# Kernel tuning notes

Measured on AMD Instinct MI355X. Metric: run time of the kernel, lower is better.

Reference implementation:

```python
"""Hybrid bidirectional encoder layer (Hymba-style parallel head groups), one shared weight set applied to two request groups.

Per layer (sandwich RMSNorm + adaLN shift/scale/gate from a per-sequence conditioning vector c):
  x <- x + 1/2 * gate1 * RMSNorm_post(SwiGLU_1(mod(RMSNorm_pre(x))))
  x <- x + gate2 * RMSNorm_post(W_out [PoolMixer(z_pool) | BiRWKV7(z_rwkv)]),  z = mod(RMSNorm_pre(x)) @ W_in
  x <- x + 1/2 * gate3 * RMSNorm_post(SwiGLU_2(mod(RMSNorm_pre(x))))
Inputs: x_prompt (BATCH, SEQ, D_MODEL), x_sample (DEC_BATCH, DEC_SEQ, D_MODEL),
        c_prompt (BATCH, D_MODEL), c_sample (DEC_BATCH, D_MODEL), weights with leading DEPTH axis.
Outputs: (y_prompt (BATCH, SEQ, D_MODEL), y_sample (DEC_BATCH, DEC_SEQ, D_MODEL)).
"""
import jax, jax.numpy as jnp
from jax import lax

D_MODEL = 1024
BATCH = 8
SEQ = 4096
DEPTH = 1
DEC_BATCH = 8
DEC_SEQ = 8192

D_POOL = D_MODEL // 2
D_RWKV = D_MODEL - D_POOL
POOL_WINDOWS = (2, 4, 8, 16)
N_POOL_GROUPS = len(POOL_WINDOWS)
POOL_GROUP = D_POOL // N_POOL_GROUPS
HEAD_DIM = 64
N_HEADS = D_RWKV // HEAD_DIM
R_DECAY = 64
R_AAA = 64
R_GATE = 160
N_DIR = 2
D_FF = 2816
P_RWKV = 3 * D_RWKV + N_DIR * R_DECAY + N_DIR * R_AAA + R_GATE
P_IN = D_POOL + P_RWKV
N_MOD = 9
RMS_EPS = 1e-6
GN_EPS = 64e-5
L2_EPS = 1e-12


def rmsnorm(x, g):
    x32 = x.astype(jnp.float32)
    y = x32 * lax.rsqrt(jnp.mean(x32 * x32, axis=-1, keepdims=True) + RMS_EPS) * g.astype(jnp.float32)
    return y.astype(x.dtype)


def modulate(h, shift, scale):
    return h * (1 + scale) + shift


def swiglu(h, w1, w3, w2):
    return (jax.nn.silu(h @ w1) * (h @ w3)) @ w2


def token_shift(z, mu):
    prev = jnp.pad(z[:, :-1], ((0, 0), (1, 0), (0, 0)))
    nxt = jnp.pad(z[:, 1:], ((0, 0), (0, 1), (0, 0)))
    return z + (0.5 * (prev + nxt) - z) * mu


def pool_mixer(z, pool_w, pool_scale):
    B, T, _ = z.shape
    z = z.astype(jnp.float32)
    cs = jnp.concatenate([jnp.zeros((B, 1, D_POOL), jnp.float32), jnp.cumsum(z, axis=1)], axis=1)
    t = jnp.arange(T)
    outs = []
    for gi, win in enumerate(POOL_WINDOWS):
        sl = slice(gi * POOL_GROUP, (gi + 1) * POOL_GROUP)
        lo = jnp.clip(t - win // 2, 0, T)
        hi = jnp.clip(t + win // 2, 0, T)
        csg = cs[..., sl]
        wsum = jnp.take(csg, hi, axis=1) - jnp.take(csg, lo, axis=1)
        count = (hi - lo).astype(jnp.float32)[None, :, None]
        outs.append(wsum / count - z[..., sl])
    p = jnp.stack(outs, axis=2)
    p = jnp.einsum('btgc,gcd->btgd', p, pool_w.astype(jnp.float32))
    return p.reshape(B, T, D_POOL) * pool_scale.astype(jnp.float32)


def wkv_scan(r, decay, k, v, kk, a, reverse):
    B, T, H, N = r.shape
    xs = tuple(jnp.moveaxis(t_, 1, 0) for t_ in (r, decay, k, v, -kk, kk * a))

    def step(S, inp):
        r_t, w_t, k_t, v_t, na_t, b_t = inp
        sa = jnp.einsum('bhvk,bhk->bhv', S, na_t)
        S = S * w_t[:, :, None, :] + sa[..., None] * b_t[:, :, None, :] + v_t[..., None] * k_t[:, :, None, :]
        y = jnp.einsum('bhvk,bhk->bhv', S, r_t)
        return S, y

    S0 = jnp.zeros((B, H, N, N), jnp.float32)
    _, y = lax.scan(step, S0, xs, reverse=reverse)
    return jnp.moveaxis(y, 0, 1)


def rwkv7_mixer(z, w0, w2, a0, a2, g2, k_k, k_a, r_k, lnx_g, lnx_b):
    B, T, _ = z.shape
    f32 = jnp.float32
    z = z.astype(f32)
    hd = lambda t_: t_.reshape(t_.shape[:-1] + (N_HEADS, HEAD_DIM))
    r = hd(z[..., 0:D_RWKV])
    k = hd(z[..., D_RWKV:2 * D_RWKV])
    v = hd(z[..., 2 * D_RWKV:3 * D_RWKV])
    o = 3 * D_RWKV
    zw = (z[..., o:o + R_DECAY], z[..., o + R_DECAY:o + 2 * R_DECAY])
    o += 2 * R_DECAY
    za = (z[..., o:o + R_AAA], z[..., o + R_AAA:o + 2 * R_AAA])
    o += 2 * R_AAA
    zg = z[..., o:o + R_GATE]
    kkh = hd(k_k.astype(f32))
    kah = hd(k_a.astype(f32))
    rkh = hd(r_k.astype(f32))
    kk = k * kkh
    kk = kk / jnp.maximum(jnp.sqrt(jnp.sum(kk * kk, axis=-1, keepdims=True)), L2_EPS)
    ys = []
    bonus = []
    for d in range(N_DIR):
        w_log = -jax.nn.softplus(-(w0[d].astype(f32) + jnp.tanh(zw[d]) @ w2[d].astype(f32))) - 0.5
        decay = hd(jnp.exp(-jnp.exp(w_log)))
        a = hd(jax.nn.sigmoid(a0[d].astype(f32) + za[d] @ a2[d].astype(f32)))
        k_d = k * (1 + (a - 1) * kah)
        ys.append(wkv_scan(r, decay, k_d, v, kk, a, reverse=(d == 1)))
        bonus.append(jnp.sum(r * k_d * rkh, axis=-1, keepdims=True) * v)
    y = ys[0] + ys[1]
    mean = jnp.mean(y, axis=-1, keepdims=True)
    var = jnp.mean(jnp.square(y - mean), axis=-1, keepdims=True)
    y = (y - mean) * lax.rsqrt(var + GN_EPS) * hd(lnx_g.astype(f32)) + hd(lnx_b.astype(f32))
    g = jax.nn.sigmoid(zg) @ g2.astype(f32)
    return (y + bonus[0] + bonus[1]).reshape(B, T, D_RWKV) * g


def encoder_layer(x, c, ada_w, ada_b, n1_pre, n1_post, f1_w1, f1_w3, f1_w2,
                  nm_pre, nm_post, w_in, shift_mu, pool_w, pool_scale,
                  w0, w2, a0, a2, g2, k_k, k_a, r_k, lnx_g, lnx_b, w_out,
                  n2_pre, n2_post, f2_w1, f2_w3, f2_w2):
    B = x.shape[0]
    mod = (jax.nn.silu(c) @ ada_w + ada_b).reshape(B, N_MOD, D_MODEL)[:, :, None, :]
    h = modulate(rmsnorm(x, n1_pre), mod[:, 0], mod[:, 1])
    x = x + 0.5 * mod[:, 2] * rmsnorm(swiglu(h, f1_w1, f1_w3, f1_w2), n1_post)
    h = modulate(rmsnorm(x, nm_pre), mod[:, 3], mod[:, 4])
    z = h @ w_in
    zp = z[..., :D_POOL]
    zr = token_shift(z[..., D_POOL:], shift_mu)
    m = jnp.concatenate([pool_mixer(zp, pool_w, pool_scale),
                         rwkv7_mixer(zr, w0, w2, a0, a2, g2, k_k, k_a, r_k, lnx_g, lnx_b)], axis=-1)
    m = m.astype(x.dtype) @ w_out
    x = x + mod[:, 5] * rmsnorm(m, nm_post)
    h = modulate(rmsnorm(x, n2_pre), mod[:, 6], mod[:, 7])
    x = x + 0.5 * mod[:, 8] * rmsnorm(swiglu(h, f2_w1, f2_w3, f2_w2), n2_post)
    return x


def encoder_trunk(x, c, params):
    for i in range(DEPTH):
        x = encoder_layer(x, c, *[p[i] for p in params])
    return x


def setup_inputs(seed: int = 0) -> dict:
    key = jax.random.key(seed)
    ks = iter(jax.random.split(key, 48))
    f32 = jnp.float32
    nrm = lambda shape, scale: scale * jax.random.normal(next(ks), shape, f32)
    L, D, F = DEPTH, D_MODEL, D_FF
    return {
        "x_prompt": nrm((BATCH, SEQ, D), 1.0),
        "x_sample": nrm((DEC_BATCH, DEC_SEQ, D), 1.0),
        "c_prompt": nrm((BATCH, D), 1.0),
        "c_sample": nrm((DEC_BATCH, D), 1.0),
        "ada_w": nrm((L, D, N_MOD * D), 0.5 * D ** -0.5),
        "ada_b": nrm((L, N_MOD * D), 0.01),
        "n1_pre": 1.0 + nrm((L, D), 0.05),
        "n1_post": 1.0 + nrm((L, D), 0.05),
        "f1_w1": nrm((L, D, F), D ** -0.5),
        "f1_w3": nrm((L, D, F), D ** -0.5),
        "f1_w2": nrm((L, F, D), F ** -0.5),
        "nm_pre": 1.0 + nrm((L, D), 0.05),
        "nm_post": 1.0 + nrm((L, D), 0.05),
        "w_in": nrm((L, D, P_IN), D ** -0.5),
        "shift_mu": jax.random.uniform(next(ks), (L, P_RWKV), f32),
        "pool_w": nrm((L, N_POOL_GROUPS, POOL_GROUP, POOL_GROUP), POOL_GROUP ** -0.5),
        "pool_scale": 1.0 + nrm((L, D_POOL), 0.1),
        "w0": -1.0 + nrm((L, N_DIR, D_RWKV), 0.5),
        "w2": nrm((L, N_DIR, R_DECAY, D_RWKV), R_DECAY ** -0.5),
        "a0": nrm((L, N_DIR, D_RWKV), 0.5),
        "a2": nrm((L, N_DIR, R_AAA, D_RWKV), 0.5 * R_AAA ** -0.5),
        "g2": nrm((L, R_GATE, D_RWKV), R_GATE ** -0.5),
        "k_k": 0.85 + nrm((L, D_RWKV), 0.05),
        "k_a": 1.0 + nrm((L, D_RWKV), 0.05),
        "r_k": nrm((L, D_RWKV), 0.5),
        "lnx_g": 1.0 + nrm((L, D_RWKV), 0.05),
        "lnx_b": nrm((L, D_RWKV), 0.01),
        "w_out": nrm((L, D, D), D ** -0.5),
        "n2_pre": 1.0 + nrm((L, D), 0.05),
        "n2_post": 1.0 + nrm((L, D), 0.05),
        "f2_w1": nrm((L, D, F), D ** -0.5),
        "f2_w3": nrm((L, D, F), D ** -0.5),
        "f2_w2": nrm((L, F, D), F ** -0.5),
    }


def reference(x_prompt, x_sample, c_prompt, c_sample, ada_w, ada_b, n1_pre, n1_post, f1_w1, f1_w3, f1_w2,
              nm_pre, nm_post, w_in, shift_mu, pool_w, pool_scale,
              w0, w2, a0, a2, g2, k_k, k_a, r_k, lnx_g, lnx_b, w_out,
              n2_pre, n2_post, f2_w1, f2_w3, f2_w2):
    params = (ada_w, ada_b, n1_pre, n1_post, f1_w1, f1_w3, f1_w2,
              nm_pre, nm_post, w_in, shift_mu, pool_w, pool_scale,
              w0, w2, a0, a2, g2, k_k, k_a, r_k, lnx_g, lnx_b, w_out,
              n2_pre, n2_post, f2_w1, f2_w3, f2_w2)
    y_prompt = encoder_trunk(x_prompt, c_prompt, params)
    y_sample = encoder_trunk(x_sample, c_sample, params)
    return (y_prompt, y_sample)
```

## Files before the change

### kernel.hip

```cpp
#include <hip/hip_runtime.h>
#include <hip/hip_cooperative_groups.h>
#include <cstdio>
namespace cg = cooperative_groups;

#ifndef ONE_LAUNCH
#define ONE_LAUNCH 1
#endif

typedef unsigned short bf16_t;
typedef short bf16x8 __attribute__((ext_vector_type(8)));
typedef float f32x4 __attribute__((ext_vector_type(4)));
typedef float f32x2 __attribute__((ext_vector_type(2)));
#define LAS __attribute__((address_space(3)))

constexpr int D = 1024, FF = 2816, NTOK = 98304, NPROMPT = 32768, ZLD = 2560, PINW = 2464;
constexpr int NTHR = 512;
constexpr int SMEM_BYTES = 162048;

struct Params {
  const float *x_prompt, *x_sample, *c_prompt, *c_sample, *ada_w, *ada_b, *n1_pre, *n1_post, *f1_w1, *f1_w3, *f1_w2,
      *nm_pre, *nm_post, *w_in, *shift_mu, *pool_w, *pool_scale, *w0, *w2, *a0, *a2, *g2, *k_k, *k_a, *r_k, *lnx_g, *lnx_b,
      *w_out, *n2_pre, *n2_post, *f2_w1, *f2_w3, *f2_w2;
  float* out;
  char* ws;
};
#define PREF const __attribute__((address_space(4))) Params&
constexpr size_t al256(size_t b) { return (b + 255) & ~(size_t)255; }
constexpr size_t OFF_W13A = 0;
constexpr size_t OFF_W13B = OFF_W13A + al256((size_t)2 * FF * D * 2);
constexpr size_t OFF_W2A = OFF_W13B + al256((size_t)2 * FF * D * 2);
constexpr size_t OFF_W2B = OFF_W2A + al256((size_t)D * FF * 2);
constexpr size_t OFF_WINT = OFF_W2B + al256((size_t)D * FF * 2);
constexpr size_t OFF_WOUTT = OFF_WINT + al256((size_t)ZLD * D * 2);
constexpr size_t OFF_MOD = OFF_WOUTT + al256((size_t)D * D * 2);
constexpr size_t OFF_SBON = OFF_MOD + al256((size_t)16 * 9216 * 4);
constexpr size_t OFF_RH = OFF_SBON + al256((size_t)NTOK * 16 * 4);
constexpr size_t OFF_RY = OFF_RH + al256((size_t)NTOK * D * 2);
constexpr size_t OFF_RU = OFF_RY + al256((size_t)NTOK * D * 2);
constexpr size_t WS_NEED = OFF_RU + al256((size_t)NTOK * FF * 2);
#define P_W13A ((bf16_t*)(p.ws + OFF_W13A))
#define P_W13B ((bf16_t*)(p.ws + OFF_W13B))
#define P_W2A ((bf16_t*)(p.ws + OFF_W2A))
#define P_W2B ((bf16_t*)(p.ws + OFF_W2B))
#define P_WINT ((bf16_t*)(p.ws + OFF_WINT))
#define P_WOUTT ((bf16_t*)(p.ws + OFF_WOUTT))
#define P_MOD ((float*)(p.ws + OFF_MOD))
#define P_SBON ((float*)(p.ws + OFF_SBON))
#define P_RH ((bf16_t*)(p.ws + OFF_RH))
#define P_RY ((bf16_t*)(p.ws + OFF_RY))
#define P_RU ((bf16_t*)(p.ws + OFF_RU))

typedef __bf16 bf16x2_t __attribute__((ext_vector_type(2)));
__device__ __forceinline__ unsigned cvt_pk_bf16(float lo, float hi) {
  f32x2 v = {lo, hi};
  bf16x2_t b = __builtin_convertvector(v, bf16x2_t);
  return __builtin_bit_cast(unsigned, b);
}
__device__ __forceinline__ float bf_lo(unsigned u) { return __uint_as_float(u << 16); }
__device__ __forceinline__ float bf_hi(unsigned u) { return __uint_as_float(u & 0xffff0000u); }
__device__ __forceinline__ float bf2f(bf16_t b) { return __uint_as_float(((unsigned)b) << 16); }
__device__ __forceinline__ void unpack8(uint4 v, float* o) {
  o[0] = bf_lo(v.x); o[1] = bf_hi(v.x); o[2] = bf_lo(v.y); o[3] = bf_hi(v.y);
  o[4] = bf_lo(v.z); o[5] = bf_hi(v.z); o[6] = bf_lo(v.w); o[7] = bf_hi(v.w);
}
__device__ __forceinline__ uint4 pack8(const float* o) {
  uint4 v; v.x = cvt_pk_bf16(o[0], o[1]); v.y = cvt_pk_bf16(o[2], o[3]); v.z = cvt_pk_bf16(o[4], o[5]); v.w = cvt_pk_bf16(o[6], o[7]);
  return v;
}
__device__ __forceinline__ float sigmoidf_(float x) { return __builtin_amdgcn_rcpf(1.f + __expf(-x)); }
template <int CTRL> __device__ __forceinline__ float dpp_f(float x) {
  return __int_as_float(__builtin_amdgcn_update_dpp(0, __float_as_int(x), CTRL, 0xf, 0xf, false));
}
__device__ __forceinline__ float row16_sum(float x) {
  x += dpp_f<0x128>(x); x += dpp_f<0x124>(x); x += dpp_f<0x122>(x); x += dpp_f<0x121>(x);
  return x;
}
template <class T> __device__ __forceinline__ T sel(bool c, T a, T b) { return c ? a : b; }
__device__ __forceinline__ int opaque_tid_w(int wid) {
  int l;
  asm volatile("v_mbcnt_lo_u32_b32 %0, -1, 0\n\tv_mbcnt_hi_u32_b32 %0, -1, %0" : "=v"(l));
  return wid * 64 + l;
}
#define opaque_tid() opaque_tid_w(wid_u)
// ... 342 lines not shown
#undef SA
#undef SB
#undef STG
#undef LDA
#undef LDB
#undef MMA
}

__device__ __forceinline__ void load_shift16(const bf16_t* __restrict__ z, int row, int t, int T, int col, const float* __restrict__ mu, float* o) {
  const bf16_t* pz = z + (size_t)row * ZLD + col;
  uint4 c0 = *(const uint4*)pz, c1 = *(const uint4*)(pz + 8);
  uint4 p0 = make_uint4(0, 0, 0, 0), p1 = p0, n0 = p0, n1 = p0;
  if (t > 0) { p0 = *(const uint4*)(pz - ZLD); p1 = *(const uint4*)(pz - ZLD + 8); }
  if (t < T - 1) { n0 = *(const uint4*)(pz + ZLD); n1 = *(const uint4*)(pz + ZLD + 8); }
  float c[16], pv[16], nx[16];
  unpack8(c0, c); unpack8(c1, c + 8); unpack8(p0, pv); unpack8(p1, pv + 8); unpack8(n0, nx); unpack8(n1, nx + 8);
#pragma unroll
  for (int q = 0; q < 16; ++q) o[q] = c[q] + (0.5f * (pv[q] + nx[q]) - c[q]) * mu[col - 512 + q];
}
__device__ __forceinline__ void load_shift8(const bf16_t* __restrict__ z, int row, int t, int T, int col, const float* __restrict__ mu, float* o) {
  const bf16_t* pz = z + (size_t)row * ZLD + col;
  uint4 c0 = *(const uint4*)pz;
  uint4 p0 = make_uint4(0, 0, 0, 0), n0 = p0;
  if (t > 0) p0 = *(const uint4*)(pz - ZLD);
  if (t < T - 1) n0 = *(const uint4*)(pz + ZLD);
  float c[8], pv[8], nx[8];
  unpack8(c0, c); unpack8(p0, pv); unpack8(n0, nx);
#pragma unroll
  for (int q = 0; q < 8; ++q) o[q] = c[q] + (0.5f * (pv[q] + nx[q]) - c[q]) * mu[col - 512 + q];
}

constexpr int TC = 32;
constexpr int SV = TC * 64;
__device__ __forceinline__ void pool_tile(const bf16_t* __restrict__ z, bf16_t* __restrict__ mo, int tile, int tid) {
  const int row0 = tile * 32;
  int s, t0, T;
  row_seq(row0, s, t0, T);
  for (int idx = tid; idx < 32 * 64; idx += NTHR) {
    const int tok = idx >> 6, oc = idx & 63, row = row0 + tok, t = t0 + tok;
    const int c0 = oc * 8, half = 1 << (c0 >> 7);
    const int lo = max(t - half, 0), hi = min(t + half, T);
    float sum[8];
#pragma unroll
    for (int q = 0; q < 8; ++q) sum[q] = 0.f;
    float zc[8];
    for (int tt = lo; tt < hi; ++tt) {
      float zz[8];
      unpack8(*(const uint4*)(z + (size_t)(row + tt - t) * ZLD + c0), zz);
#pragma unroll
      for (int q = 0; q < 8; ++q) sum[q] += zz[q];
      if (tt == t) {
#pragma unroll
        for (int q = 0; q < 8; ++q) zc[q] = zz[q];
      }
    }
    const float ic = 1.f / (float)(hi - lo);
#pragma unroll
    for (int q = 0; q < 8; ++q) sum[q] = sum[q] * ic - zc[q];
    *(uint4*)(mo + (size_t)row * D + c0) = pack8(sum);
  }
}

struct Raw16 { uint4 c0, c1, p0, p1, n0, n1; };
__device__ __forceinline__ void load_raw16(Raw16& r, const bf16_t* __restrict__ z, int row, int t, int T, int col) {
  const bf16_t* pz = z + (size_t)row * ZLD + col;
  r.c0 = *(const uint4*)pz; r.c1 = *(const uint4*)(pz + 8);
  r.p0 = make_uint4(0, 0, 0, 0); r.p1 = r.p0; r.n0 = r.p0; r.n1 = r.p0;
  if (t > 0) { r.p0 = *(const uint4*)(pz - ZLD); r.p1 = *(const uint4*)(pz - ZLD + 8); }
  if (t < T - 1) { r.n0 = *(const uint4*)(pz + ZLD); r.n1 = *(const uint4*)(pz + ZLD + 8); }
}
__device__ __forceinline__ void shift16(const Raw16& r, const float* mu, float* o) {
  float c[16], pv[16], nx[16];
  unpack8(r.c0, c); unpack8(r.c1, c + 8); unpack8(r.p0, pv); unpack8(r.p1, pv + 8); unpack8(r.n0, nx); unpack8(r.n1, nx + 8);
#pragma unroll
  for (int q = 0; q < 16; ++q) o[q] = c[q] + (0.5f * (pv[q] + nx[q]) - c[q]) * mu[q];
}
__device__ __forceinline__ bf16x8 ldfrag(const bf16_t* base, int stride, int row0, int k0, int fr, int fq) {
  return *reinterpret_cast<const bf16x8*>(base + (row0 + fr) * stride + k0 + fq * 8);
}
__device__ __forceinline__ uint2 pack4(f32x4 v) { uint2 u; u.x = cvt_pk_bf16(v[0], v[1]); u.y = cvt_pk_bf16(v[2], v[3]); return u; }
#define MFMA16(a, b, c) __builtin_amdgcn_mfma_f32_16x16x32_bf16(a, b, c, 0, 0, 0)

constexpr int CS_NAB = 0, CS_NAK = 4096, CS_NBRT = 8192, CS_NKRT = 10752, CS_QT = 13312, CS_W = 15872, CS_Z = 20992, CS_GT = 26112,
              CS_RYT = 35328, CS_VN = 39936;
constexpr int CS_AT = 49152, CS_RT = CS_AT + 4608, CS_BT = CS_RT + 4608, CS_KT = CS_BT + 4608, CS_BB = 67584, CS_KB = CS_BB + 5120,
              CS_VT = CS_KB + 5120, CS_ATT = 82944, CS_PL = 92160, CS_SBF = 92416, CS_PRIV = 110848, CS_CST = 143616, CS_BL = 145664;

__device__ __forceinline__ void lds_barrier() {
  asm volatile("s_waitcnt lgkmcnt(0)" ::: "memory");
  __builtin_amdgcn_s_barrier();
  asm volatile("" ::: "memory");
}
template <int Q> __device__ __forceinline__ float quad_bcast(float x) { return dpp_f<Q * 0x55>(x); }

template <int S0> __device__ __forceinline__ void solve_steps(float (&x)[8], const float* nab, int seg) {
  if constexpr (S0 < 32) {
    const float xs = quad_bcast<(S0 >> 3)>(x[S0 & 7]);
    const f32x4 n0 = *(const f32x4*)(nab + S0 * 32 + seg * 8), n1 = *(const f32x4*)(nab + S0 * 32 + seg * 8 + 4);
    x[0] += xs * n0[0]; x[1] += xs * n0[1]; x[2] += xs * n0[2]; x[3] += xs * n0[3];
    x[4] += xs * n1[0]; x[5] += xs * n1[1]; x[6] += xs * n1[2]; x[7] += xs * n1[3];
    solve_steps<S0 + 1>(x, nab, seg);
  }
}

__device__ __forceinline__ void scan_phase(PREF p, char* smem, const int wid_u) {
  float* stepbuf = (float*)smem;
  float* Nab = (float*)(smem + CS_NAB);
  bf16_t* NakT = (bf16_t*)(smem + CS_NAK);
  bf16_t* VNb = (bf16_t*)(smem + CS_VN);
  bf16_t* NbrT = (bf16_t*)(smem + CS_NBRT);
  bf16_t* NkrT = (bf16_t*)(smem + CS_NKRT);
  bf16_t* TT = (bf16_t*)(smem + CS_QT);
  bf16_t* Wb = (bf16_t*)(smem + CS_W);
  bf16_t* Zb = (bf16_t*)(smem + CS_Z);
  bf16_t* GT = (bf16_t*)(smem + CS_GT);
  bf16_t* RyT = (bf16_t*)(smem + CS_RYT);
  bf16_t* At = (bf16_t*)(smem + CS_AT);
  bf16_t* Rt = (bf16_t*)(smem + CS_RT);
  bf16_t* Bt = (bf16_t*)(smem + CS_BT);
  bf16_t* Kt = (bf16_t*)(smem + CS_KT);
  bf16_t* Bb = (bf16_t*)(smem + CS_BB);
  bf16_t* Kb = (bf16_t*)(smem + CS_KB);
  bf16_t* VT = (bf16_t*)(smem + CS_VT);
  bf16_t* AtTb = (bf16_t*)(smem + CS_ATT);
  float* PLs = (float*)(smem + CS_PL);
  bf16_t* Sbf = (bf16_t*)(smem + CS_SBF);
  float* cst = (float*)(smem + CS_CST);
  const bf16_t* z = P_RU;
  const int tid = opaque_tid();
  const int wave = __builtin_amdgcn_readfirstlane(tid >> 6), lane = tid & 63, fr = lane & 15, fq = lane >> 4;
  const int item = blockIdx.x;
  if (item < 256) {
    const int s = item < 128 ? 8 + (item >> 4) : ((item - 128) >> 4);
    const int h = (item & 15) >> 1, d = item & 1;
    const int T = s < 8 ? 4096 : 8192, r0seq = seq_start(s), nch = T / 32;
    bf16_t* yout = P_RY + (size_t)d * NTOK * 512;
    {
      const int g = tid >> 6, k = tid & 63;
      float v;
      if (g == 0) v = p.shift_mu[2048 - 512 + d * 64 + k];
      else if (g == 1) v = p.shift_mu[2176 - 512 + d * 64 + k];
      else if (g == 2) v = p.shift_mu[1024 - 512 + h * 64 + k];
      else if (g == 3) v = p.shift_mu[512 - 512 + h * 64 + k];
      else if (g == 4) v = p.shift_mu[1536 - 512 + h * 64 + k];
      else if (g == 5) v = p.k_k[h * 64 + k];
      else if (g == 6) v = p.k_a[h * 64 + k];
      else v = p.r_k[h * 64 + k];
      cst[g * 64 + k] = v;
      for (int i = tid; i < 2 * 64 * 72 / 2; i += NTHR) ((unsigned*)Sbf)[i] = 0u;
    }
    const int role = wave >> 1, th = wave & 1;
    const int tl = lane >> 2, cq = lane & 3;
    bf16_t* Ab = (bf16_t*)(smem + CS_PRIV + (wave & 3) * 8192);
    float* tmpa = (float*)(smem + CS_PRIV + (wave & 3) * 8192 + 2560);
    uint4* Blds = (uint4*)(smem + CS_BL) + (role & 1) * 512;
    float bias[4] = {0.f, 0.f, 0.f, 0.f};
    if (role < 2) {
      const float* lsrc = sel(role != 0, p.a2, p.w2) + (size_t)d * 64 * 512 + h * 64;
      if (th == 0) {
#pragma unroll
        for (int nt = 0; nt < 4; ++nt)
#pragma unroll
          for (int ks = 0; ks < 2; ++ks) {
            float o[8];
#pragma unroll
            for (int q = 0; q < 8; ++q) o[q] = lsrc[(size_t)(ks * 32 + fq * 8 + q) * 512 + nt * 16 + fr];
            Blds[(nt * 2 + ks) * 64 + lane] = pack8(o);
          }
      }
#pragma unroll
      for (int nt = 0; nt < 4; ++nt) bias[nt] = sel(role != 0, p.a0, p.w0)[d * 512 + h * 64 + nt * 16 + fr];
    }
    const int colA = (role == 0 ? 2048 + d * 64 : role == 1 ? 2176 + d * 64 : 512 + h * 64) + cq * 16;
    const int colB = (role == 1 ? 1024 : 1536) + h * 64 + cq * 16;
    Raw16 ra, rb;
    {
      const int j = th * 16 + tl, t = d ? T - 1 - j : j, row = r0seq + t;
      if (role < 3) load_raw16(ra, z, row, t, T, colA);
      if (role == 1 || role == 2) load_raw16(rb, z, row, t, T, colB);
    }
    f32x4 Sa = {0.f, 0.f, 0.f, 0.f}, Sb = Sa;
    uint2 y_def = make_uint2(0u, 0u);
    float sb_def = 0.f;
    const int mt = wave >> 1, hn = wave & 1, nt0 = 2 * hn, nt1 = 2 * hn + 1;
    __syncthreads();

    for (int c = 0; c < nch; ++c) {
      if (role < 3) {
        const int j = th * 16 + tl;
        const int istep = c * 32 + j;
        const int t = d ? T - 1 - istep : istep;
        const int row = r0seq + t;
        float v16[16];
        if (role < 2) {
          shift16(ra, cst + role * 64 + cq * 16, v16);
          if (role == 0) {
#pragma unroll
            for (int q = 0; q < 16; ++q) { const float e = __expf(2.f * v16[q]); v16[q] = 1.f - 2.f * __builtin_amdgcn_rcpf(e + 1.f); }
          }
          *(uint4*)(Ab + tl * 72 + cq * 16) = pack8(v16);
          *(uint4*)(Ab + tl * 72 + cq * 16 + 8) = pack8(v16 + 8);
          __builtin_amdgcn_wave_barrier();
          f32x4 acc[4] = {};
#pragma unroll
          for (int ks = 0; ks < 2; ++ks) {
            const bf16x8 a = *reinterpret_cast<const bf16x8*>(Ab + fr * 72 + ks * 32 + fq * 8);
#pragma unroll
            for (int nt = 0; nt < 4; ++nt) { const uint4 bu = Blds[(nt * 2 + ks) * 64 + lane]; acc[nt] = MFMA16(a, *reinterpret_cast<const bf16x8*>(&bu), acc[nt]); }
          }
          if (role == 0) {
#pragma unroll
            for (int nt = 0; nt < 4; ++nt)
#pragma unroll
              for (int jj = 0; jj < 4; ++jj) {
                const float sg = sigmoidf_(bias[nt] + acc[nt][jj]);
                stepbuf[0 * SV + (th * 16 + fq * 4 + jj) * 64 + nt * 16 + fr] = __expf(-0.6065306597126334f * sg);
              }
            __builtin_amdgcn_wave_barrier();
            {
              float wl[16];
#pragma unroll
              for (int i = 0; i < 16; ++i) wl[i] = stepbuf[0 * SV + (th * 16 + i) * 64 + lane];
              float pr = 1.f;
#pragma unroll
              for (int i = 0; i < 16; ++i) { pr *= wl[i]; stepbuf[0 * SV + (th * 16 + i) * 64 + lane] = pr; }
            }
          } else {
#pragma unroll
            for (int nt = 0; nt < 4; ++nt)
#pragma unroll
              for (int jj = 0; jj < 4; ++jj) tmpa[(fq * 4 + jj) * 68 + nt * 16 + fr] = sigmoidf_(bias[nt] + acc[nt][jj]);
            __builtin_amdgcn_wave_barrier();
            float av[16], kd[16];
#pragma unroll
            for (int q = 0; q < 4; ++q) { f32x4 a4 = *(const f32x4*)(tmpa + tl * 68 + cq * 16 + q * 4); av[q * 4] = a4[0]; av[q * 4 + 1] = a4[1]; av[q * 4 + 2] = a4[2]; av[q * 4 + 3] = a4[3]; }
            shift16(rb, cst + 2 * 64 + cq * 16, v16);
            float kk[16], ss = 0.f;
#pragma unroll
            for (int q = 0; q < 16; ++q) { kk[q] = v16[q] * cst[5 * 64 + cq * 16 + q]; ss += kk[q] * kk[q]; }
            ss = quad_sum(ss);
            const float inv = 1.f / fmaxf(sqrtf(ss), 1e-12f);
#pragma unroll
            for (int q = 0; q < 16; ++q) { kk[q] *= inv; kd[q] = v16[q] * (1.f + (av[q] - 1.f) * cst[6 * 64 + cq * 16 + q]); }
#pragma unroll
            for (int q = 0; q < 4; ++q) {
              *(f32x4*)(stepbuf + 3 * SV + j * 64 + cq * 16 + q * 4) = (f32x4){-kk[q * 4], -kk[q * 4 + 1], -kk[q * 4 + 2], -kk[q * 4 + 3]};
              *(f32x4*)(stepbuf + 4 * SV + j * 64 + cq * 16 + q * 4) = (f32x4){kk[q * 4] * av[q * 4], kk[q * 4 + 1] * av[q * 4 + 1], kk[q * 4 + 2] * av[q * 4 + 2], kk[q * 4 + 3] * av[q * 4 + 3]};
              *(f32x4*)(stepbuf + 1 * SV + j * 64 + cq * 16 + q * 4) = (f32x4){kd[q * 4], kd[q * 4 + 1], kd[q * 4 + 2], kd[q * 4 + 3]};
            }
          }
        } else {
          shift16(ra, cst + 3 * 64 + cq * 16, v16);
#pragma unroll
          for (int q = 0; q < 4; ++q) *(f32x4*)(stepbuf + 2 * SV + j * 64 + cq * 16 + q * 4) = (f32x4){v16[q * 4], v16[q * 4 + 1], v16[q * 4 + 2], v16[q * 4 + 3]};
          shift16(rb, cst + 4 * 64 + cq * 16, v16);
#pragma unroll
          for (int q = 0; q < 4; ++q) *(f32x4*)(stepbuf + 5 * SV + j * 64 + cq * 16 + q * 4) = (f32x4){v16[q * 4], v16[q * 4 + 1], v16[q * 4 + 2], v16[q * 4 + 3]};
        }
      }
      if (c > 0) {
        const int ip = (c - 1) * 32 + hn * 16 + fr, tp = d ? T - 1 - ip : ip;
        *(uint2*)(yout + (size_t)(r0seq + tp) * 512 + h * 64 + mt * 16 + fq * 4) = y_def;
        if (role == 2 && cq == 0) { const int is_ = (c - 1) * 32 + th * 16 + tl, tg = d ? T - 1 - is_ : is_; P_SBON[((size_t)(r0seq + tg) * 8 + h) * 2 + d] = sb_def; }
      }
      if (role < 3 && c + 1 < nch) {
        const int is2 = (c + 1) * 32 + th * 16 + tl;
        const int t2 = d ? T - 1 - is2 : is2;
        const int row2 = r0seq + t2;
        load_raw16(ra, z, row2, t2, T, colA);
        if (role >= 1) load_raw16(rb, z, row2, t2, T, colB);
      }
      lds_barrier();
      {
        const int k = lane, seg = wave;
        const float* sw = stepbuf + 0 * SV + k;
        const float P15 = sw[15 * 64];
        const float hiF = seg >= 4 ? P15 : 1.f;
        float P[5];
        P[0] = seg == 0 ? 1.f : sw[(4 * seg - 1) * 64] * (seg > 4 ? P15 : 1.f);
#pragma unroll
        for (int i = 0; i < 4; ++i) P[i + 1] = sw[(4 * seg + i) * 64] * hiF;
        const float PL = sw[31 * 64] * P15;
        if (role == 2) {
          const int j = th * 16 + tl;
          float bs = 0.f;
#pragma unroll
          for (int q = 0; q < 16; ++q) bs += stepbuf[2 * SV + j * 64 + cq * 16 + q] * stepbuf[1 * SV + j * 64 + cq * 16 + q] * cst[7 * 64 + cq * 16 + q];
          bs = quad_sum(bs);
          sb_def = bs;
        }
        f32x4 bb, kb, at, vv;
#pragma unroll
        for (int i = 0; i < 4; ++i) {
          const int t = 4 * seg + i;
          const float inv = __builtin_amdgcn_rcpf(P[i + 1]);
          const float a_ = P[i] * stepbuf[3 * SV + t * 64 + k];
          const float rraw = stepbuf[2 * SV + t * 64 + k], kraw = stepbuf[1 * SV + t * 64 + k];
          const float r_ = P[i + 1] * rraw;
          const float b_ = stepbuf[4 * SV + t * 64 + k] * inv;
          const float k_ = kraw * inv;

          At[t * 72 + k] = (bf16_t)(cvt_pk_bf16(a_, 0.f) & 0xffff);
          Rt[t * 72 + k] = (bf16_t)(cvt_pk_bf16(r_, 0.f) & 0xffff);
// ... 10 lines not shown
      }
      lds_barrier();
      {
        const int mat = wave >> 1, mts = wave & 1;
        const bf16_t* As = (mat & 1) ? Kt : Bt;
        const bf16_t* Bs = (mat & 2) ? Rt : At;
        f32x4 acc[2] = {};
#pragma unroll
        for (int ks = 0; ks < 2; ++ks) {
          const bf16x8 a = ldfrag(As, 72, mts * 16, ks * 32, fr, fq);
#pragma unroll
          for (int nt = 0; nt < 2; ++nt) acc[nt] = MFMA16(a, ldfrag(Bs, 72, nt * 16, ks * 32, fr, fq), acc[nt]);
        }
#pragma unroll
        for (int nt = 0; nt < 2; ++nt) {
          const int tcol = nt * 16 + fr;
          f32x4 v = acc[nt];
#pragma unroll
          for (int jj = 0; jj < 4; ++jj) {
            const int srow = mts * 16 + fq * 4 + jj;
            const bool keep = (mat & 2) ? (srow <= tcol) : (srow < tcol);
            v[jj] = keep ? v[jj] : 0.f;
          }
          if (mat == 0) {
#pragma unroll
            for (int jj = 0; jj < 4; ++jj) Nab[(mts * 16 + fq * 4 + jj) * 32 + tcol] = v[jj];
          } else {
            bf16_t* dst = mat == 1 ? NakT : mat == 2 ? NbrT : NkrT;
            *(uint2*)(dst + tcol * 40 + mts * 16 + fq * 4) = pack4(v);
          }
        }
      }
      lds_barrier();
      if (wave < 2) {
        const int seg = lane & 3, rrow = wave * 16 + (lane >> 2);
        float x[8];
#pragma unroll
        for (int i = 0; i < 8; ++i) x[i] = (seg * 8 + i == rrow) ? 1.f : 0.f;
        solve_steps<0>(x, Nab, seg);
#pragma unroll
        for (int i = 0; i < 8; ++i) TT[(seg * 8 + i) * 40 + rrow] = (bf16_t)(cvt_pk_bf16(x[i], 0.f) & 0xffff);
      } else if (wave < 6) {
        const int vtile = wave - 2;
        const bf16x8 vf = ldfrag(VT, 40, vtile * 16, 0, fr, fq);
        const f32x4 zero = {0.f, 0.f, 0.f, 0.f};
#pragma unroll
        for (int tt = 0; tt < 2; ++tt) {
          const f32x4 acc = MFMA16(ldfrag(NakT, 40, tt * 16, 0, fr, fq), vf, zero);
          *(uint2*)(VNb + (vtile * 16 + fr) * 40 + tt * 16 + fq * 4) = pack4(acc);
        }
      }
      lds_barrier();
      {
        const int tt = wave & 1, rt = wave >> 1;
        const f32x4 zero = {0.f, 0.f, 0.f, 0.f};
        const bf16x8 tf = ldfrag(TT, 40, tt * 16, 0, fr, fq);
        const f32x4 zacc = MFMA16(tf, ldfrag(VNb, 40, rt * 16, 0, fr, fq), zero);
        const f32x4 wacc = MFMA16(tf, ldfrag(AtTb, 40, rt * 16, 0, fr, fq), zero);
        *(uint2*)(Zb + (rt * 16 + fr) * 40 + tt * 16 + fq * 4) = pack4(zacc);
        *(uint2*)(Wb + (rt * 16 + fr) * 40 + tt * 16 + fq * 4) = pack4(wacc);
      }
      lds_barrier();
      f32x4 yacc = {0.f, 0.f, 0.f, 0.f};
      {
        const float pl0 = PLs[nt0 * 16 + fr], pl1 = PLs[nt1 * 16 + fr];
        Sa = Sa * pl0; Sb = Sb * pl1;
        const bf16x8 zf = ldfrag(Zb, 40, mt * 16, 0, fr, fq), vf = ldfrag(VT, 40, mt * 16, 0, fr, fq), wf = ldfrag(Wb, 40, mt * 16, 0, fr, fq);
        const bf16x8 bb0 = ldfrag(Bb, 40, nt0 * 16, 0, fr, fq), bb1 = ldfrag(Bb, 40, nt1 * 16, 0, fr, fq);
        const bf16x8 kb0 = ldfrag(Kb, 40, nt0 * 16, 0, fr, fq), kb1 = ldfrag(Kb, 40, nt1 * 16, 0, fr, fq);
        const bf16x8 nbr = ldfrag(NbrT, 40, hn * 16, 0, fr, fq), nkr = ldfrag(NkrT, 40, hn * 16, 0, fr, fq);
        Sa = MFMA16(zf, bb0, Sa); Sa = MFMA16(vf, kb0, Sa);
        Sb = MFMA16(zf, bb1, Sb); Sb = MFMA16(vf, kb1, Sb);
        yacc = MFMA16(zf, nbr, yacc); yacc = MFMA16(vf, nkr, yacc);
        const f32x4 zero = {0.f, 0.f, 0.f, 0.f};
// ... 97 lines not shown
#pragma unroll
      for (int mt = 0; mt < 2; ++mt) a[mt] = *reinterpret_cast<const bf16x8*>(Ag + (mt * 16 + fr) * 200 + ks * 32 + fq * 8);
#pragma unroll
      for (int mt = 0; mt < 2; ++mt)
#pragma unroll
        for (int nt = 0; nt < 4; ++nt) acc[mt][nt] = __builtin_amdgcn_mfma_f32_16x16x32_bf16(a[mt], Bg[nt][ks], acc[mt][nt], 0, 0, 0);
    }
#pragma unroll
    for (int mt = 0; mt < 2; ++mt)
#pragma unroll
      for (int jj = 0; jj < 4; ++jj) {
        const int tok = mt * 16 + fq * 4 + jj, row = row0 + tok;
        float yv[4], sm_ = 0.f;
#pragma unroll
        for (int nt = 0; nt < 4; ++nt) { yv[nt] = ys[tok * 516 + w * 64 + nt * 16 + fr]; sm_ += yv[nt]; }
        const float mean = row16_sum(sm_) * (1.f / 64.f);
        float vs = 0.f;
#pragma unroll
        for (int nt = 0; nt < 4; ++nt) { yv[nt] -= mean; vs += yv[nt] * yv[nt]; }
        const float rs = rsqrtf(row16_sum(vs) * (1.f / 64.f) + 64e-5f);
        const float2 sb2 = *(const float2*)(P_SBON + ((size_t)row * 8 + w) * 2);
        const float sbs = sb2.x + sb2.y;
#pragma unroll
        for (int nt = 0; nt < 4; ++nt) {
          const float vv = bf2f(vt[tok * 520 + w * 64 + nt * 16 + fr]);
          const float o = (yv[nt] * rs * lng[nt] + lnb[nt] + sbs * vv) * acc[mt][nt][jj];
          mo[(size_t)row * D + 512 + w * 64 + nt * 16 + fr] = (bf16_t)(cvt_pk_bf16(o, 0.f) & 0xffff);
        }
      }
    __syncthreads();
  }
}

constexpr int NPHASE = 13;
__device__ __forceinline__ void do_phase(PREF p, int ph, char* smem, const int wid_u) {
  if (ph == 0) prep_phase(p, smem, wid_u);
  else if (ph == 1) row_phase<0>(p.x_prompt, p.x_sample, nullptr, nullptr, P_RH, P_MOD, nullptr, p.n1_pre, 0, 0.f, 0, wid_u);
  else if (ph == 4 || ph == 9) {
    const bool f = ph == 4;
    float* outp = p.out;
    row_phase<1>(sel(f, p.x_prompt, (const float*)outp), sel(f, p.x_sample, (const float*)(outp + (size_t)NPROMPT * D)), outp, P_RY, P_RH, P_MOD,
                 sel(f, p.n1_post, p.nm_post), sel(f, p.nm_pre, p.n2_pre), f ? 2 : 5, f ? 0.5f : 1.0f, f ? 3 : 6, wid_u);
  }
  else if (ph == 12) row_phase<2>(p.out, p.out + (size_t)NPROMPT * D, p.out, P_RY, nullptr, P_MOD, p.n2_post, nullptr, 8, 0.5f, 0, wid_u);
  else if (ph == 6) scan_phase(p, smem, wid_u);
  else if (ph == 7) post_phase(p, smem, wid_u);
  else {
    const bf16_t *A, *Bt; bf16_t* C; int N, K, ldc, epi;
    if (ph == 2 || ph == 10) { A = P_RH; Bt = sel(ph == 2, P_W13A, P_W13B); C = P_RU; N = 2 * FF; K = D; ldc = FF; epi = 1; }
    else if (ph == 3 || ph == 11) { A = P_RU; Bt = sel(ph == 3, P_W2A, P_W2B); C = P_RY; N = D; K = FF; ldc = D; epi = 0; }
    else if (ph == 5) { A = P_RH; Bt = P_WINT; C = P_RU; N = ZLD; K = D; ldc = ZLD; epi = 0; }
    else { A = P_RH; Bt = P_WOUTT; C = P_RY; N = D; K = D; ldc = D; epi = 0; }
    gemm_phase(A, Bt, C, NTOK, N, K, ldc, epi, smem, wid_u);
  }
}

extern __shared__ __attribute__((aligned(16))) char dyn_smem[];

__global__ void __launch_bounds__(NTHR, 2) mega_kernel(Params p) {
  cg::grid_group grid = cg::this_grid();
  const int wid_u = __builtin_amdgcn_readfirstlane(threadIdx.x >> 6);
  typedef const __attribute__((address_space(4))) Params* KP;
  const KP kp0 = (KP)__builtin_amdgcn_kernarg_segment_ptr();
#pragma unroll 1
  for (int ph = 0; ph < NPHASE; ++ph) {
    KP kp = kp0;
    asm volatile("" : "+s"(kp));
    do_phase(*kp, ph, dyn_smem, wid_u);
#ifdef PROBE_REPEAT
    if (ph == PROBE_REPEAT) { grid.sync(); do_phase(*kp, ph, dyn_smem, wid_u); }
#endif
    if (ph + 1 < NPHASE) grid.sync();
  }
}

__global__ void __launch_bounds__(NTHR, 2) phase_kernel(Params p, int ph) {
  const int wid_u = __builtin_amdgcn_readfirstlane(threadIdx.x >> 6);
  do_phase(*(const __attribute__((address_space(4))) Params*)__builtin_amdgcn_kernarg_segment_ptr(), ph, dyn_smem, wid_u);
}

extern "C" void kernel_launch(void* const* d_in, const int* in_sizes, int n_in, void* d_out, int out_size, void* d_ws, size_t ws_size,
                              hipStream_t stream) {
  Params p{};
// ... 27 lines not shown
```

Measured before the change: 6.741 ms.

## Precompute LoRA inputs in new phase, register-blocked pooling, blocked triangular solve

Adds a grid-wide phase that token-shifts and tanh-activates the decay/aaa LoRA inputs into a bf16 workspace buffer. The scan then loads these straight into MFMA fragments, removing the per-chunk LDS staging and tanh from its serial path. Pooling now computes four consecutive tokens per thread with a register sliding window, and token-shift constants are pre-folded into two coefficients. The 32x32 triangular solve is split into two 16x16 diagonal solves plus MFMA off-diagonal blocks. The cost is an extra phase, a grid sync and a global round trip for the 256-wide buffer.

Result: faster. 6.562 ms (-2.7%).

```diff
diff --git a/kernel.hip b/kernel.hip
--- a/kernel.hip
+++ b/kernel.hip
@@ -15,7 +15,7 @@
 
 constexpr int D = 1024, FF = 2816, NTOK = 98304, NPROMPT = 32768, ZLD = 2560, PINW = 2464;
 constexpr int NTHR = 512;
-constexpr int SMEM_BYTES = 162048;
+constexpr int SMEM_BYTES = 162304;
 
 struct Params {
   const float *x_prompt, *x_sample, *c_prompt, *c_sample, *ada_w, *ada_b, *n1_pre, *n1_post, *f1_w1, *f1_w3, *f1_w2,
@@ -37,7 +37,8 @@
 constexpr size_t OFF_RH = OFF_SBON + al256((size_t)NTOK * 16 * 4);
 constexpr size_t OFF_RY = OFF_RH + al256((size_t)NTOK * D * 2);
 constexpr size_t OFF_RU = OFF_RY + al256((size_t)NTOK * D * 2);
-constexpr size_t WS_NEED = OFF_RU + al256((size_t)NTOK * FF * 2);
+constexpr size_t OFF_ALORA = OFF_RU + al256((size_t)NTOK * FF * 2);
+constexpr size_t WS_NEED = OFF_ALORA + al256((size_t)NTOK * 256 * 2);
 #define P_W13A ((bf16_t*)(p.ws + OFF_W13A))
 #define P_W13B ((bf16_t*)(p.ws + OFF_W13B))
 #define P_W2A ((bf16_t*)(p.ws + OFF_W2A))
@@ -49,6 +50,7 @@
 #define P_RH ((bf16_t*)(p.ws + OFF_RH))
 #define P_RY ((bf16_t*)(p.ws + OFF_RY))
 #define P_RU ((bf16_t*)(p.ws + OFF_RU))
+#define P_ALORA ((bf16_t*)(p.ws + OFF_ALORA))
 
 typedef __bf16 bf16x2_t __attribute__((ext_vector_type(2)));
 __device__ __forceinline__ unsigned cvt_pk_bf16(float lo, float hi) {
@@ -457,48 +459,87 @@
 
 constexpr int TC = 32;
 constexpr int SV = TC * 64;
+__device__ __forceinline__ void lora_prep_phase(PREF p, const int wid_u) {
+  const int tid = opaque_tid();
+  const bf16_t* z = P_RU;
+  bf16_t* al = P_ALORA;
+  const float* mu = p.shift_mu;
+  for (int task = blockIdx.x * NTHR + tid; task < NTOK * 32; task += gridDim.x * NTHR) {
+    const int row = task >> 5, oc = task & 31;
+    int s, t, T;
+    row_seq(row, s, t, T);
+    float o[8];
+    load_shift8(z, row, t, T, 2048 + oc * 8, mu, o);
+    if (oc < 16) {
+#pragma unroll
+      for (int q = 0; q < 8; ++q) { const float e = __expf(2.f * o[q]); o[q] = 1.f - 2.f * __builtin_amdgcn_rcpf(e + 1.f); }
+    }
+    *(uint4*)(al + (size_t)row * 256 + oc * 8) = pack8(o);
+  }
+}
+
+template <int HALF>
+__device__ __forceinline__ void pool_seg(const bf16_t* __restrict__ z, bf16_t* __restrict__ mo, int row_base, int tbase, int T, int c0) {
+  constexpr int NR = 2 * HALF + 3;
+  float acc[4][8], zc[4][8];
+#pragma unroll
+  for (int i = 0; i < 4; ++i)
+#pragma unroll
+    for (int q = 0; q < 8; ++q) { acc[i][q] = 0.f; zc[i][q] = 0.f; }
+#pragma unroll
+  for (int r = 0; r < NR; ++r) {
+    const int tt = tbase - HALF + r;
+    uint4 u = make_uint4(0, 0, 0, 0);
+    if (tt >= 0 && tt < T) u = *(const uint4*)(z + (size_t)(row_base - HALF + r) * ZLD + c0);
+    float v[8];
+    unpack8(u, v);
+#pragma unroll
+    for (int i = 0; i < 4; ++i) {
+      if (r >= i && r < i + 2 * HALF) {
+#pragma unroll
+        for (int q = 0; q < 8; ++q) acc[i][q] += v[q];
+      }
+      if (r == HALF + i) {
+#pragma unroll
+        for (int q = 0; q < 8; ++q) zc[i][q] = v[q];
+      }
+    }
+  }
+#pragma unroll
+  for (int i = 0; i < 4; ++i) {
+    const int ti = tbase + i;
+    const float ic = 1.f / (float)(min(ti + HALF, T) - max(ti - HALF, 0));
+    float o[8];
+#pragma unroll
+    for (int q = 0; q < 8; ++q) o[q] = acc[i][q] * ic - zc[i][q];
+    *(uint4*)(mo + (size_t)(row_base + i) * D + c0) = pack8(o);
+  }
+}
 __device__ __forceinline__ void pool_tile(const bf16_t* __restrict__ z, bf16_t* __restrict__ mo, int tile, int tid) {
   const int row0 = tile * 32;
   int s, t0, T;
   row_seq(row0, s, t0, T);
-  for (int idx = tid; idx < 32 * 64; idx += NTHR) {
-    const int tok = idx >> 6, oc = idx & 63, row = row0 + tok, t = t0 + tok;
-    const int c0 = oc * 8, half = 1 << (c0 >> 7);
-    const int lo = max(t - half, 0), hi = min(t + half, T);
-    float sum[8];
-#pragma unroll
-    for (int q = 0; q < 8; ++q) sum[q] = 0.f;
-    float zc[8];
-    for (int tt = lo; tt < hi; ++tt) {
-      float zz[8];
-      unpack8(*(const uint4*)(z + (size_t)(row + tt - t) * ZLD + c0), zz);
-#pragma unroll
-      for (int q = 0; q < 8; ++q) sum[q] += zz[q];
-      if (tt == t) {
-#pragma unroll
-        for (int q = 0; q < 8; ++q) zc[q] = zz[q];
-      }
-    }
-    const float ic = 1.f / (float)(hi - lo);
-#pragma unroll
-    for (int q = 0; q < 8; ++q) sum[q] = sum[q] * ic - zc[q];
-    *(uint4*)(mo + (size_t)row * D + c0) = pack8(sum);
-  }
+  const int oc = tid >> 3, seg = tid & 7, c0 = oc * 8, grp = __builtin_amdgcn_readfirstlane(oc >> 4);
+  const int rb = row0 + seg * 4, tb = t0 + seg * 4;
+  if (grp == 0) pool_seg<1>(z, mo, rb, tb, T, c0);
+  else if (grp == 1) pool_seg<2>(z, mo, rb, tb, T, c0);
+  else if (grp == 2) pool_seg<4>(z, mo, rb, tb, T, c0);
+  else pool_seg<8>(z, mo, rb, tb, T, c0);
 }
 
 struct Raw16 { uint4 c0, c1, p0, p1, n0, n1; };
 __device__ __forceinline__ void load_raw16(Raw16& r, const bf16_t* __restrict__ z, int row, int t, int T, int col) {
-  const bf16_t* pz = z + (size_t)row * ZLD + col;
+  const bf16_t* pz = z + (unsigned)(row * ZLD + col);
   r.c0 = *(const uint4*)pz; r.c1 = *(const uint4*)(pz + 8);
   r.p0 = make_uint4(0, 0, 0, 0); r.p1 = r.p0; r.n0 = r.p0; r.n1 = r.p0;
   if (t > 0) { r.p0 = *(const uint4*)(pz - ZLD); r.p1 = *(const uint4*)(pz - ZLD + 8); }
   if (t < T - 1) { r.n0 = *(const uint4*)(pz + ZLD); r.n1 = *(const uint4*)(pz + ZLD + 8); }
 }
-__device__ __forceinline__ void shift16(const Raw16& r, const float* mu, float* o) {
+__device__ __forceinline__ void shift16(const Raw16& r, const float* c1, const float* c2, float* o) {
   float c[16], pv[16], nx[16];
   unpack8(r.c0, c); unpack8(r.c1, c + 8); unpack8(r.p0, pv); unpack8(r.p1, pv + 8); unpack8(r.n0, nx); unpack8(r.n1, nx + 8);
 #pragma unroll
-  for (int q = 0; q < 16; ++q) o[q] = c[q] + (0.5f * (pv[q] + nx[q]) - c[q]) * mu[q];
+  for (int q = 0; q < 16; ++q) o[q] = c[q] * c1[q] + (pv[q] + nx[q]) * c2[q];
 }
 __device__ __forceinline__ bf16x8 ldfrag(const bf16_t* base, int stride, int row0, int k0, int fr, int fq) {
   return *reinterpret_cast<const bf16x8*>(base + (row0 + fr) * stride + k0 + fq * 8);
@@ -509,7 +550,7 @@
 constexpr int CS_NAB = 0, CS_NAK = 4096, CS_NBRT = 8192, CS_NKRT = 10752, CS_QT = 13312, CS_W = 15872, CS_Z = 20992, CS_GT = 26112,
               CS_RYT = 35328, CS_VN = 39936;
 constexpr int CS_AT = 49152, CS_RT = CS_AT + 4608, CS_BT = CS_RT + 4608, CS_KT = CS_BT + 4608, CS_BB = 67584, CS_KB = CS_BB + 5120,
-              CS_VT = CS_KB + 5120, CS_ATT = 82944, CS_PL = 92160, CS_SBF = 92416, CS_PRIV = 110848, CS_CST = 143616, CS_BL = 145664;
+              CS_VT = CS_KB + 5120, CS_ATT = 82944, CS_PL = 92160, CS_SBF = 92416, CS_PRIV = 110848, CS_CST = 143616, CS_BL = 145920;
 
 __device__ __forceinline__ void lds_barrier() {
   asm volatile("s_waitcnt lgkmcnt(0)" ::: "memory");
@@ -528,11 +569,23 @@
   }
 }
 
+template <int S0> __device__ __forceinline__ void solve16(float (&x)[8], const float* nb) {
+  if constexpr (S0 < 16) {
+    const float xs = (S0 >> 3) ? dpp_f<0xF5>(x[S0 & 7]) : dpp_f<0xA0>(x[S0 & 7]);
+    const f32x4 n0 = *(const f32x4*)(nb + S0 * 32), n1 = *(const f32x4*)(nb + S0 * 32 + 4);
+    x[0] += xs * n0[0]; x[1] += xs * n0[1]; x[2] += xs * n0[2]; x[3] += xs * n0[3];
+    x[4] += xs * n1[0]; x[5] += xs * n1[1]; x[6] += xs * n1[2]; x[7] += xs * n1[3];
+    solve16<S0 + 1>(x, nb);
+  }
+}
+
 __device__ __forceinline__ void scan_phase(PREF p, char* smem, const int wid_u) {
   float* stepbuf = (float*)smem;
   float* Nab = (float*)(smem + CS_NAB);
   bf16_t* NakT = (bf16_t*)(smem + CS_NAK);
   bf16_t* VNb = (bf16_t*)(smem + CS_VN);
+  bf16_t* T11b = (bf16_t*)(smem + CS_VN + 5120);
+  bf16_t* M1T = (bf16_t*)(smem + CS_VN + 5120 + 1280);
   bf16_t* NbrT = (bf16_t*)(smem + CS_NBRT);
   bf16_t* NkrT = (bf16_t*)(smem + CS_NKRT);
   bf16_t* TT = (bf16_t*)(smem + CS_QT);
@@ -562,21 +615,22 @@
     bf16_t* yout = P_RY + (size_t)d * NTOK * 512;
     {
       const int g = tid >> 6, k = tid & 63;
+      const float muk = p.shift_mu[1024 - 512 + h * 64 + k], mur = p.shift_mu[512 - 512 + h * 64 + k], muv = p.shift_mu[1536 - 512 + h * 64 + k];
       float v;
-      if (g == 0) v = p.shift_mu[2048 - 512 + d * 64 + k];
-      else if (g == 1) v = p.shift_mu[2176 - 512 + d * 64 + k];
-      else if (g == 2) v = p.shift_mu[1024 - 512 + h * 64 + k];
-      else if (g == 3) v = p.shift_mu[512 - 512 + h * 64 + k];
-      else if (g == 4) v = p.shift_mu[1536 - 512 + h * 64 + k];
+      if (g == 0) v = 0.5f * muk;
+      else if (g == 1) v = 0.5f * mur;
+      else if (g == 2) v = 1.f - muk;
+      else if (g == 3) v = 1.f - mur;
+      else if (g == 4) v = 1.f - muv;
       else if (g == 5) v = p.k_k[h * 64 + k];
       else if (g == 6) v = p.k_a[h * 64 + k];
       else v = p.r_k[h * 64 + k];
       cst[g * 64 + k] = v;
+      if (g == 0) cst[8 * 64 + k] = 0.5f * muv;
       for (int i = tid; i < 2 * 64 * 72 / 2; i += NTHR) ((unsigned*)Sbf)[i] = 0u;
     }
     const int role = wave >> 1, th = wave & 1;
     const int tl = lane >> 2, cq = lane & 3;
-    bf16_t* Ab = (bf16_t*)(smem + CS_PRIV + (wave & 3) * 8192);
     float* tmpa = (float*)(smem + CS_PRIV + (wave & 3) * 8192 + 2560);
     uint4* Blds = (uint4*)(smem + CS_BL) + (role & 1) * 512;
     float bias[4] = {0.f, 0.f, 0.f, 0.f};
@@ -596,13 +650,19 @@
 #pragma unroll
       for (int nt = 0; nt < 4; ++nt) bias[nt] = sel(role != 0, p.a0, p.w0)[d * 512 + h * 64 + nt * 16 + fr];
     }
-    const int colA = (role == 0 ? 2048 + d * 64 : role == 1 ? 2176 + d * 64 : 512 + h * 64) + cq * 16;
+    const int colA = 512 + h * 64 + cq * 16;
     const int colB = (role == 1 ? 1024 : 1536) + h * 64 + cq * 16;
+    const int alo = (role == 0 ? d * 64 : 128 + d * 64) + fq * 8;
     Raw16 ra, rb;
     {
       const int j = th * 16 + tl, t = d ? T - 1 - j : j, row = r0seq + t;
-      if (role < 3) load_raw16(ra, z, row, t, T, colA);
+      if (role == 2) load_raw16(ra, z, row, t, T, colA);
       if (role == 1 || role == 2) load_raw16(rb, z, row, t, T, colB);
+      if (role < 2) {
+        const int j2 = th * 16 + fr, t2 = d ? T - 1 - j2 : j2;
+        const bf16_t* ap = P_ALORA + (unsigned)((r0seq + t2) * 256 + alo);
+        ra.c0 = *(const uint4*)ap; ra.c1 = *(const uint4*)(ap + 32);
+      }
     }
     f32x4 Sa = {0.f, 0.f, 0.f, 0.f}, Sb = Sa;
     uint2 y_def = make_uint2(0u, 0u);
@@ -618,18 +678,11 @@
         const int row = r0seq + t;
         float v16[16];
         if (role < 2) {
-          shift16(ra, cst + role * 64 + cq * 16, v16);
-          if (role == 0) {
-#pragma unroll
-            for (int q = 0; q < 16; ++q) { const float e = __expf(2.f * v16[q]); v16[q] = 1.f - 2.f * __builtin_amdgcn_rcpf(e + 1.f); }
-          }
-          *(uint4*)(Ab + tl * 72 + cq * 16) = pack8(v16);
-          *(uint4*)(Ab + tl * 72 + cq * 16 + 8) = pack8(v16 + 8);
-          __builtin_amdgcn_wave_barrier();
           f32x4 acc[4] = {};
 #pragma unroll
           for (int ks = 0; ks < 2; ++ks) {
-            const bf16x8 a = *reinterpret_cast<const bf16x8*>(Ab + fr * 72 + ks * 32 + fq * 8);
+            const uint4 au = ks == 0 ? ra.c0 : ra.c1;
+            const bf16x8 a = *reinterpret_cast<const bf16x8*>(&au);
 #pragma unroll
             for (int nt = 0; nt < 4; ++nt) { const uint4 bu = Blds[(nt * 2 + ks) * 64 + lane]; acc[nt] = MFMA16(a, *reinterpret_cast<const bf16x8*>(&bu), acc[nt]); }
           }
@@ -659,7 +712,7 @@
             float av[16], kd[16];
 #pragma unroll
             for (int q = 0; q < 4; ++q) { f32x4 a4 = *(const f32x4*)(tmpa + tl * 68 + cq * 16 + q * 4); av[q * 4] = a4[0]; av[q * 4 + 1] = a4[1]; av[q * 4 + 2] = a4[2]; av[q * 4 + 3] = a4[3]; }
-            shift16(rb, cst + 2 * 64 + cq * 16, v16);
+            shift16(rb, cst + 2 * 64 + cq * 16, cst + 0 * 64 + cq * 16, v16);
             float kk[16], ss = 0.f;
 #pragma unroll
             for (int q = 0; q < 16; ++q) { kk[q] = v16[q] * cst[5 * 64 + cq * 16 + q]; ss += kk[q] * kk[q]; }
@@ -675,10 +728,10 @@
             }
           }
         } else {
-          shift16(ra, cst + 3 * 64 + cq * 16, v16);
+          shift16(ra, cst + 3 * 64 + cq * 16, cst + 1 * 64 + cq * 16, v16);
 #pragma unroll
           for (int q = 0; q < 4; ++q) *(f32x4*)(stepbuf + 2 * SV + j * 64 + cq * 16 + q * 4) = (f32x4){v16[q * 4], v16[q * 4 + 1], v16[q * 4 + 2], v16[q * 4 + 3]};
-          shift16(rb, cst + 4 * 64 + cq * 16, v16);
+          shift16(rb, cst + 4 * 64 + cq * 16, cst + 8 * 64 + cq * 16, v16);
 #pragma unroll
           for (int q = 0; q < 4; ++q) *(f32x4*)(stepbuf + 5 * SV + j * 64 + cq * 16 + q * 4) = (f32x4){v16[q * 4], v16[q * 4 + 1], v16[q * 4 + 2], v16[q * 4 + 3]};
         }
@@ -692,8 +745,13 @@
         const int is2 = (c + 1) * 32 + th * 16 + tl;
         const int t2 = d ? T - 1 - is2 : is2;
         const int row2 = r0seq + t2;
-        load_raw16(ra, z, row2, t2, T, colA);
+        if (role == 2) load_raw16(ra, z, row2, t2, T, colA);
         if (role >= 1) load_raw16(rb, z, row2, t2, T, colB);
+        if (role < 2) {
+          const int is3 = (c + 1) * 32 + th * 16 + fr, t3 = d ? T - 1 - is3 : is3;
+          const bf16_t* ap = P_ALORA + (unsigned)((r0seq + t3) * 256 + alo);
+          ra.c0 = *(const uint4*)ap; ra.c1 = *(const uint4*)(ap + 32);
+        }
       }
       lds_barrier();
       {
@@ -770,14 +828,42 @@
         }
       }
       lds_barrier();
-      if (wave < 2) {
-        const int seg = lane & 3, rrow = wave * 16 + (lane >> 2);
+      if (wave == 0) {
+        const int irow = lane >> 1, hb = lane & 1, blk = lane >> 5, il = irow & 15;
         float x[8];
 #pragma unroll
-        for (int i = 0; i < 8; ++i) x[i] = (seg * 8 + i == rrow) ? 1.f : 0.f;
-        solve_steps<0>(x, Nab, seg);
-#pragma unroll
-        for (int i = 0; i < 8; ++i) TT[(seg * 8 + i) * 40 + rrow] = (bf16_t)(cvt_pk_bf16(x[i], 0.f) & 0xffff);
+        for (int i = 0; i < 8; ++i) x[i] = (hb * 8 + i == il) ? 1.f : 0.f;
+        const float* nb = Nab + (blk * 16) * 32 + blk * 16 + hb * 8;
+        solve16<0>(x, nb);
+#pragma unroll
+        for (int i = 0; i < 8; ++i) TT[(blk * 16 + hb * 8 + i) * 40 + blk * 16 + il] = (bf16_t)(cvt_pk_bf16(x[i], 0.f) & 0xffff);
+        if (blk == 0) *(uint4*)(T11b + il * 40 + hb * 8) = pack8(x);
+        __builtin_amdgcn_wave_barrier();
+        const f32x4 zero = {0.f, 0.f, 0.f, 0.f};
+        bf16x8 zf;
+#pragma unroll
+        for (int i = 0; i < 8; ++i) zf[i] = 0;
+        bf16x8 n12 = zf, t22 = zf, t11 = zf;
+        if (fq < 2) {
+          float o[8];
+          const f32x4 n0 = *(const f32x4*)(Nab + fr * 32 + 16 + fq * 8), n1 = *(const f32x4*)(Nab + fr * 32 + 16 + fq * 8 + 4);
+          o[0] = n0[0]; o[1] = n0[1]; o[2] = n0[2]; o[3] = n0[3]; o[4] = n1[0]; o[5] = n1[1]; o[6] = n1[2]; o[7] = n1[3];
+          uint4 u = pack8(o);
+          n12 = *reinterpret_cast<bf16x8*>(&u);
+          t22 = *reinterpret_cast<const bf16x8*>(TT + (16 + fr) * 40 + 16 + fq * 8);
+          t11 = *reinterpret_cast<const bf16x8*>(T11b + fr * 40 + fq * 8);
+        }
+        const f32x4 m1 = MFMA16(n12, t22, zero);
+        *(uint2*)(M1T + fr * 40 + fq * 4) = pack4(m1);
+        __builtin_amdgcn_wave_barrier();
+        bf16x8 m1f = zf;
+        if (fq < 2) m1f = *reinterpret_cast<const bf16x8*>(M1T + fr * 40 + fq * 8);
+        const f32x4 t12 = MFMA16(t11, m1f, zero);
+        *(uint2*)(TT + (16 + fr) * 40 + fq * 4) = pack4(t12);
+      } else if (wave == 1) {
+        unsigned z0;
+        asm volatile("v_mov_b32 %0, 0" : "=v"(z0));
+        *(uint2*)(TT + (lane >> 2) * 40 + 16 + (lane & 3) * 4) = make_uint2(z0, z0);
       } else if (wave < 6) {
         const int vtile = wave - 2;
         const bf16x8 vf = ldfrag(VT, 40, vtile * 16, 0, fr, fq);
@@ -941,23 +1027,24 @@
   }
 }
 
-constexpr int NPHASE = 13;
+constexpr int NPHASE = 14;
 __device__ __forceinline__ void do_phase(PREF p, int ph, char* smem, const int wid_u) {
   if (ph == 0) prep_phase(p, smem, wid_u);
   else if (ph == 1) row_phase<0>(p.x_prompt, p.x_sample, nullptr, nullptr, P_RH, P_MOD, nullptr, p.n1_pre, 0, 0.f, 0, wid_u);
-  else if (ph == 4 || ph == 9) {
+  else if (ph == 4 || ph == 10) {
     const bool f = ph == 4;
     float* outp = p.out;
     row_phase<1>(sel(f, p.x_prompt, (const float*)outp), sel(f, p.x_sample, (const float*)(outp + (size_t)NPROMPT * D)), outp, P_RY, P_RH, P_MOD,
                  sel(f, p.n1_post, p.nm_post), sel(f, p.nm_pre, p.n2_pre), f ? 2 : 5, f ? 0.5f : 1.0f, f ? 3 : 6, wid_u);
   }
-  else if (ph == 12) row_phase<2>(p.out, p.out + (size_t)NPROMPT * D, p.out, P_RY, nullptr, P_MOD, p.n2_post, nullptr, 8, 0.5f, 0, wid_u);
-  else if (ph == 6) scan_phase(p, smem, wid_u);
-  else if (ph == 7) post_phase(p, smem, wid_u);
+  else if (ph == 13) row_phase<2>(p.out, p.out + (size_t)NPROMPT * D, p.out, P_RY, nullptr, P_MOD, p.n2_post, nullptr, 8, 0.5f, 0, wid_u);
+  else if (ph == 6) lora_prep_phase(p, wid_u);
+  else if (ph == 7) scan_phase(p, smem, wid_u);
+  else if (ph == 8) post_phase(p, smem, wid_u);
   else {
     const bf16_t *A, *Bt; bf16_t* C; int N, K, ldc, epi;
-    if (ph == 2 || ph == 10) { A = P_RH; Bt = sel(ph == 2, P_W13A, P_W13B); C = P_RU; N = 2 * FF; K = D; ldc = FF; epi = 1; }
-    else if (ph == 3 || ph == 11) { A = P_RU; Bt = sel(ph == 3, P_W2A, P_W2B); C = P_RY; N = D; K = FF; ldc = D; epi = 0; }
+    if (ph == 2 || ph == 11) { A = P_RH; Bt = sel(ph == 2, P_W13A, P_W13B); C = P_RU; N = 2 * FF; K = D; ldc = FF; epi = 1; }
+    else if (ph == 3 || ph == 12) { A = P_RU; Bt = sel(ph == 3, P_W2A, P_W2B); C = P_RY; N = D; K = FF; ldc = D; epi = 0; }
     else if (ph == 5) { A = P_RH; Bt = P_WINT; C = P_RU; N = ZLD; K = D; ldc = ZLD; epi = 0; }
     else { A = P_RH; Bt = P_WOUTT; C = P_RY; N = D; K = D; ldc = D; epi = 0; }
     gemm_phase(A, Bt, C, NTOK, N, K, ldc, epi, smem, wid_u);
```
